# Performance work log

Measured on AMD Instinct MI355X. Metric: run time of the kernel, lower is better.

The kernel has to match this reference:

```python
import jax
import jax.numpy as jnp
from jax import lax

D_MODEL = 1024
BATCH = 8
SEQ = 2048
DEPTH = 1

GRID_W = 64
CTX_LEN = 256
POOL_GROUPS = 4
POOL_WINDOWS = (2, 4, 8, 16)
POOL_WIDTH = D_MODEL // 2
POOL_GROUP_DIM = POOL_WIDTH // POOL_GROUPS
RET_HEADS = 8
RET_QK_DIM = D_MODEL // 16
RET_V_DIM = D_MODEL // 8
RET_QK_WIDTH = RET_HEADS * RET_QK_DIM
RET_V_WIDTH = RET_HEADS * RET_V_DIM
RET_CHUNK = 128
K_SCALE = RET_QK_DIM ** -0.5
ROPE_BASE = 10000.0
D_FF = ((8 * D_MODEL + 3 * 256 - 1) // (3 * 256)) * 256
EPS = 1e-6

P_OFF = 0
Q_OFF = P_OFF + POOL_WIDTH
K_OFF = Q_OFF + RET_QK_WIDTH
V_OFF = K_OFF + RET_QK_WIDTH
G_OFF = V_OFF + RET_V_WIDTH
GA_OFF = G_OFF + RET_V_WIDTH
GB_OFF = GA_OFF + D_MODEL
IN_WIDTH = GB_OFF + D_MODEL


def rms_norm(x, gain):
    xf = x.astype(jnp.float32)
    y = xf * lax.rsqrt(jnp.mean(xf * xf, axis=-1, keepdims=True) + EPS)
    return (y * gain.astype(jnp.float32)).astype(x.dtype)


def modulate(h, shift, scale):
    return h * (1.0 + scale) + shift


def swiglu(h, w1, w3, w2):
    return (jax.nn.silu(h @ w1) * (h @ w3)) @ w2


def centred_box_mean(u, window, axis):
    n = u.shape[axis]
    cs = jnp.cumsum(u.astype(jnp.float32), axis=axis)
    pad = [(0, 0)] * u.ndim
    pad[axis] = (1, 0)
    cs = jnp.pad(cs, pad)
    pos = jnp.arange(n)
    lo = jnp.clip(pos - window // 2, 0, n)
    hi = jnp.clip(pos + (window - window // 2), 0, n)
    total = jnp.take(cs, hi, axis=axis) - jnp.take(cs, lo, axis=axis)
    shape = [1] * u.ndim
    shape[axis] = n
    count = (hi - lo).astype(jnp.float32).reshape(shape)
    return (total / count).astype(u.dtype)


def pool_mixer(u, rows, w_pool, pool_scale):
    B, L, _ = u.shape
    groups = jnp.split(u, POOL_GROUPS, axis=-1)
    diffs = []
    for g, w in enumerate(POOL_WINDOWS):
        ug = groups[g]
        if rows is None:
            m = centred_box_mean(ug, w, 1)
        else:
            grid = ug.reshape(B, rows, GRID_W, POOL_GROUP_DIM)
            m = centred_box_mean(centred_box_mean(grid, w, 2), w, 1).reshape(B, L, POOL_GROUP_DIM)
        diffs.append(m - ug)
    d = jnp.stack(diffs, axis=2)
    y = jnp.einsum('blgc,gcd->blgd', d, w_pool)
    return y.reshape(B, L, POOL_WIDTH) * pool_scale


def rope_2d(length, dtype):
    t = jnp.arange(length)
    row = (t // GRID_W).astype(jnp.float32)
    col = (t % GRID_W).astype(jnp.float32)
    n_freq = RET_QK_DIM // 4
    inv_freq = ROPE_BASE ** (-jnp.arange(n_freq, dtype=jnp.float32) / n_freq)
    ang = jnp.concatenate([row[:, None] * inv_freq, col[:, None] * inv_freq], axis=-1)
    return jnp.cos(ang).astype(dtype), jnp.sin(ang).astype(dtype)


def apply_rope(t, cos, sin):
    half = t.shape[-1] // 2
    t1, t2 = t[..., :half], t[..., half:]
    cos = cos[None, :, None, :]
    sin = sin[None, :, None, :]
    return jnp.concatenate([t1 * cos - t2 * sin, t1 * sin + t2 * cos], axis=-1)


def chunk_retention(q, k, v, log_gamma, s0, include_diag):
    B, L, H, _ = q.shape
    Dv = v.shape[-1]
    C = RET_CHUNK
    n = L // C
    lg = log_gamma.astype(jnp.float32)
    idx = jnp.arange(C, dtype=jnp.float32)
    diff = idx[:, None] - idx[None, :]
    keep = (diff >= 0) if include_diag else (diff > 0)
    intra = jnp.where(keep[None], jnp.exp(lg[:, None, None] * jnp.maximum(diff, 0.0)[None]), 0.0).astype(q.dtype)
    q_dec = jnp.exp(lg[:, None] * (idx + 1.0)).astype(q.dtype)
    k_dec = jnp.exp(lg[:, None] * (C - 1.0 - idx)).astype(q.dtype)
    c_dec = jnp.exp(lg * C).astype(q.dtype)

    def to_chunks(t):
        return t.reshape(B, n, C, H, t.shape[-1]).transpose(1, 0, 3, 2, 4)

    def step(state, chunk):
        qi, ki, vi = chunk
        scores = jnp.einsum('bhqd,bhkd->bhqk', qi, ki) * intra[None]
        out = (jnp.einsum('bhqk,bhkv->bhqv', scores, vi)
               + jnp.einsum('bhqd,bhdv->bhqv', qi * q_dec[None, :, :, None], state))
        state = (state * c_dec[None, :, None, None]
                 + jnp.einsum('bhkd,bhkv->bhdv', ki * k_dec[None, :, :, None], vi))
        return state, out

    _, out = lax.scan(step, s0, (to_chunks(q), to_chunks(k), to_chunks(v)))
    return out.transpose(1, 0, 3, 2, 4).reshape(B, L, H, Dv)


def bidir_retention(q, k, v, lg_f, lg_b, s_f, s_b):
    y_f = chunk_retention(q, k, v, lg_f, s_f, True)
    y_b = chunk_retention(jnp.flip(q, 1), jnp.flip(k, 1), jnp.flip(v, 1), lg_b, s_b, False)
    return y_f + jnp.flip(y_b, 1)


def context_final_states(k, v, lg_f, lg_b):
    Lc = k.shape[1]
    pos = jnp.arange(Lc, dtype=jnp.float32)
    w_f = jnp.exp(lg_f.astype(jnp.float32)[:, None] * (Lc - 1.0 - pos)).astype(k.dtype)
    w_b = jnp.exp(lg_b.astype(jnp.float32)[:, None] * pos).astype(k.dtype)
    s_f = jnp.einsum('hl,blhd,blhv->bhdv', w_f, k, v)
    s_b = jnp.einsum('hl,blhd,blhv->bhdv', w_b, k, v)
    return s_f, s_b


def head_group_norm(y, gain):
    B, L, H, Dv = y.shape
    yf = y.astype(jnp.float32)
    mu = jnp.mean(yf, axis=-1, keepdims=True)
    var = jnp.mean(jnp.square(yf - mu), axis=-1, keepdims=True)
    yn = ((yf - mu) * lax.rsqrt(var + EPS)).reshape(B, L, H * Dv)
    return (yn * gain.astype(jnp.float32)).astype(y.dtype)


def token_mixers(z, rows, rope, s_f, s_b, lg_f, lg_b, w_pool, pool_scale, gn_w, w_pa, w_rb, w_o):
    B, L, _ = z.shape
    u = z[..., P_OFF:Q_OFF]
    q = z[..., Q_OFF:K_OFF].reshape(B, L, RET_HEADS, RET_QK_DIM)
    k = z[..., K_OFF:V_OFF].reshape(B, L, RET_HEADS, RET_QK_DIM) * K_SCALE
    v = z[..., V_OFF:G_OFF].reshape(B, L, RET_HEADS, RET_V_DIM)
    g = z[..., G_OFF:GA_OFF]
    gate_a = jax.nn.sigmoid(z[..., GA_OFF:GB_OFF])
    gate_b = jax.nn.sigmoid(z[..., GB_OFF:IN_WIDTH])
    branch_a = pool_mixer(u, rows, w_pool, pool_scale) @ w_pa
    if rope is not None:
        q = apply_rope(q, rope[0], rope[1])
        k = apply_rope(k, rope[0], rope[1])
    y = bidir_retention(q, k, v, lg_f, lg_b, s_f, s_b)
    y = head_group_norm(y, gn_w) * jax.nn.silu(g)
    branch_b = y @ w_rb
    return (gate_a * branch_a + gate_b * branch_b) @ w_o


def setup_inputs(seed: int = 0) -> dict:
    key = jax.random.key(seed)
    ks = jax.random.split(key, 21)

    def nrm(k, shape, scale):
        return jax.random.normal(k, shape, jnp.float32) * scale

    decay_logit = jnp.log(2.0 ** (5.0 + jnp.arange(RET_HEADS, dtype=jnp.float32)) - 1.0)
    return {
        'x': nrm(ks[0], (BATCH, SEQ, D_MODEL), 1.0),
        'c': nrm(ks[1], (BATCH, D_MODEL), 1.0),
        'ctx': nrm(ks[2], (BATCH, CTX_LEN, D_MODEL), 1.0),
        'c_ctx': nrm(ks[3], (D_MODEL,), 1.0),
        'w_ada': nrm(ks[4], (DEPTH, D_MODEL, 6 * D_MODEL), 0.5 * D_MODEL ** -0.5),
        'b_ada': nrm(ks[5], (DEPTH, 6 * D_MODEL), 0.01),
        'norm_mix': 1.0 + nrm(ks[6], (DEPTH, D_MODEL), 0.05),
        'norm_ffn': 1.0 + nrm(ks[7], (DEPTH, D_MODEL), 0.05),
        'w_in': nrm(ks[8], (DEPTH, D_MODEL, IN_WIDTH), D_MODEL ** -0.5),
        'w_pool': nrm(ks[9], (DEPTH, POOL_GROUPS, POOL_GROUP_DIM, POOL_GROUP_DIM), POOL_GROUP_DIM ** -0.5),
        'pool_scale': 1.0 + nrm(ks[10], (DEPTH, POOL_WIDTH), 0.1),
        'ret_decay_f': decay_logit + nrm(ks[11], (DEPTH, RET_HEADS), 0.1),
        'ret_decay_b': decay_logit + nrm(ks[12], (DEPTH, RET_HEADS), 0.1),
        'ret_gn_w': 1.0 + nrm(ks[13], (DEPTH, RET_V_WIDTH), 0.05),
        'w_pa': nrm(ks[14], (DEPTH, POOL_WIDTH, D_MODEL), POOL_WIDTH ** -0.5),
        'w_rb': nrm(ks[15], (DEPTH, RET_V_WIDTH, D_MODEL), RET_V_WIDTH ** -0.5),
        'w_o': nrm(ks[16], (DEPTH, D_MODEL, D_MODEL), D_MODEL ** -0.5),
        'w_ff1': nrm(ks[17], (DEPTH, D_MODEL, D_FF), D_MODEL ** -0.5),
        'w_ff3': nrm(ks[18], (DEPTH, D_MODEL, D_FF), D_MODEL ** -0.5),
        'w_ff2': nrm(ks[19], (DEPTH, D_FF, D_MODEL), D_FF ** -0.5),
        'norm_final': 1.0 + nrm(ks[20], (D_MODEL,), 0.05),
    }


def reference(x, c, ctx, c_ctx, w_ada, b_ada, norm_mix, norm_ffn, w_in, w_pool, pool_scale,
              ret_decay_f, ret_decay_b, ret_gn_w, w_pa, w_rb, w_o, w_ff1, w_ff3, w_ff2, norm_final):
    B, L, _ = x.shape
    rows = L // GRID_W
    rope = rope_2d(L, x.dtype)
    silu_c = jax.nn.silu(c)
    silu_cc = jax.nn.silu(c_ctx)
    for l in range(DEPTH):
        update_ctx = l < DEPTH - 1
        mod = silu_c @ w_ada[l] + b_ada[l]
        sh_m, sc_m, g_m, sh_f, sc_f, g_f = [m[:, None, :] for m in jnp.split(mod, 6, axis=-1)]
        mod_c = silu_cc @ w_ada[l] + b_ada[l]
        shc_m, scc_m, gc_m, shc_f, scc_f, gc_f = jnp.split(mod_c, 6, axis=-1)
        lg_f = jax.nn.log_sigmoid(ret_decay_f[l])
        lg_b = jax.nn.log_sigmoid(ret_decay_b[l])
        mixer_params = (lg_f, lg_b, w_pool[l], pool_scale[l], ret_gn_w[l], w_pa[l], w_rb[l], w_o[l])

        hc = modulate(rms_norm(ctx, norm_mix[l]), shc_m, scc_m)
        if update_ctx:
            zc = hc @ w_in[l]
            kc_raw, vc_raw = zc[..., K_OFF:V_OFF], zc[..., V_OFF:G_OFF]
        else:
            kvc = hc @ w_in[l][:, K_OFF:G_OFF]
            kc_raw, vc_raw = kvc[..., :RET_QK_WIDTH], kvc[..., RET_QK_WIDTH:]
        Lc = ctx.shape[1]
        kc = kc_raw.reshape(B, Lc, RET_HEADS, RET_QK_DIM) * K_SCALE
        vc = vc_raw.reshape(B, Lc, RET_HEADS, RET_V_DIM)
        s_f, s_b = context_final_states(kc, vc, lg_f, lg_b)

        h = modulate(rms_norm(x, norm_mix[l]), sh_m, sc_m)
        x = x + g_m * token_mixers(h @ w_in[l], rows, rope, s_f, s_b, *mixer_params)
        h = modulate(rms_norm(x, norm_ffn[l]), sh_f, sc_f)
        x = x + g_f * swiglu(h, w_ff1[l], w_ff3[l], w_ff2[l])

        if update_ctx:
            zero_state = jnp.zeros((B, RET_HEADS, RET_QK_DIM, RET_V_DIM), ctx.dtype)
            ctx = ctx + gc_m * token_mixers(zc, None, None, zero_state, zero_state, *mixer_params)
            hc = modulate(rms_norm(ctx, norm_ffn[l]), shc_f, scc_f)
            ctx = ctx + gc_f * swiglu(hc, w_ff1[l], w_ff3[l], w_ff2[l])
    return rms_norm(x, norm_final)
```

## Files before the change

### kernel.hip

```cpp
#include <hip/hip_runtime.h>
#include <hip/hip_cooperative_groups.h>
#include <cstdio>
#include <cstdint>
namespace cg = cooperative_groups;

#ifndef MK_PER_PHASE
#define MK_PER_PHASE 0
#endif

namespace pg8 {
#define PG8_LAS __attribute__((address_space(3)))
typedef unsigned short bf16_t;
typedef short bf16x8 __attribute__((ext_vector_type(8)));
typedef float f32x4 __attribute__((ext_vector_type(4)));
typedef unsigned u32x4 __attribute__((ext_vector_type(4)));
constexpr int BM = 256, BK = 64, HALF = 128, HTB = HALF * BK * 2  , STAGE_BYTES = 8 * HTB, NXCD = 8, WGM = 8;

__host__ __device__ __forceinline__ int lds_byte(int r, int c) { const int st = (r >> 4) * 2 + (c >> 5), rr = r & 15, cc = c & 31, ob = rr * 64 + cc * 2; return st * 1024 + (ob ^ (((ob >> 9) & 1) << 5)); }
__host__ __device__ __forceinline__ void stage_rc(int b, int& R, int& C) { const int st = b / 1024, sb = b % 1024, swz = sb ^ (((sb >> 9) & 1) << 5); R = (st >> 1) * 16 + swz / 64; C = (st & 1) * 32 + (swz % 64) / 2; }
__host__ __device__ __forceinline__ int perm32(int rho) { const int n = rho >> 4, i = rho & 15; return 8 * (i >> 2) + 4 * n + (i & 3); }

struct Unit { int pm, pn, g; };
struct Gemm { const bf16_t* A; const bf16_t* Bt; const bf16_t* A2; const bf16_t* Bt2; int K;
    __device__ __forceinline__ const char* abase(const Unit& u) const { return (const char*)(u.g ? A2 : A) + (size_t)u.pm * (size_t)(2 * HALF) * K * 2; }
// ... 118 lines not shown
                    for (int n = 0; n < 2; ++n) acc[a][b][m][n] = (f32x4){0.f, 0.f, 0.f, 0.f};
        cur = nxt; cA = nA; cB = nB; ++ui;
        if constexpr (ALIGN_EPI) { if (wr == 1) PG8_BAR; }
    }
    PG8_WAIT_V(0);
    if constexpr (!ALIGN_EPI) { if (wr == 0) PG8_BAR; }
    PG8_BAR;
    if constexpr (Epi::AFTER_DRAIN) { E.fused(acc, cur, wr, wc, fr, fq, lds, wid, lane); S.done(cur); }
#undef PG8_SA
#undef PG8_SB
#undef PG8_STAGE
#undef PG8_LDA
#undef PG8_LDB
#undef PG8_MMA
#undef PG8_WAIT_V
#undef PG8_WAIT_L
#undef PG8_BAR
#undef PG8_SCHED
}
}

using pg8::f32x4; using pg8::bf16x8; using pg8::u32x4; using pg8::Unit;
#define LAS __attribute__((address_space(3)))
typedef unsigned short bf16;
typedef unsigned u32x2 __attribute__((ext_vector_type(2)));
typedef float f32x2_t __attribute__((ext_vector_type(2)));
typedef __bf16 bf16x2_t __attribute__((ext_vector_type(2)));
#define LDS_WAIT() asm volatile("s_waitcnt lgkmcnt(0)" ::: "memory")

constexpr int NWAVES = 8, NTHR = 512;
constexpr int DM = 1024, NB = 8, SL = 2048, MT = NB * SL, LCX = 256, MCX = NB * LCX;
constexpr int INW = 5632, DFF = 2816, PWD = 512, NH = 8, DK = 64, DV = 128;
constexpr int Q_OFF = 512, K_OFF = 1024, V_OFF = 1536, G_OFF = 2560, GA_OFF = 3584, GB_OFF = 4608;
constexpr int NPOS = 18, NCH = 16, MODW = 6 * DM, NKC = 4;
constexpr float EPS = 1e-6f, LOG2E = 1.4426950408889634f;
constexpr int LDS_BYTES = 147456;
constexpr int NPHASE = 12;
#ifndef MK_REPS
#define MK_REPS {1,1,1,1,1,1,1,1,1,1,1,1}
#endif
__device__ constexpr int REPS[NPHASE] = MK_REPS;

constexpr size_t MiB = 1u << 20;
constexpr size_t WS_W13 = 1 * MiB, WS_W2 = 12 * MiB, WS_WCOMB = 17 * MiB + MiB / 2, WS_WRB = 18 * MiB + MiB / 2, WS_WO = 20 * MiB + MiB / 2;
constexpr size_t WS_MODP = 22 * MiB + MiB / 2, WS_MOD = 23 * MiB + MiB / 2, WS_Z = 24 * MiB, WS_SA = 200 * MiB, WS_END = 256 * MiB;
constexpr size_t WS_WIN = WS_SA, WS_H = WS_SA + 11 * MiB, WS_HC = WS_SA + 43 * MiB, WS_ZC = WS_SA + 47 * MiB;
constexpr size_t WS_D = WS_SA, WS_ST = WS_SA + 16 * MiB, WS_MERGED = WS_SA + 16 * MiB, WS_H2 = WS_SA, WS_HMID = WS_Z;
static_assert(WS_ZC + (size_t)MCX * 1536 * 2 <= WS_END && WS_ST + (size_t)64 * 16 * 16384 * 2 <= WS_END && WS_Z + (size_t)MT * INW * 2 <= WS_SA, "ws map");
static_assert((size_t)NKC * 9 * MODW * 4 <= MiB && (size_t)64 * NPOS * 16384 * 2 <= (size_t)MT * DM * 4, "ws map 2");

__device__ __forceinline__ unsigned pk2(float lo, float hi) { f32x2_t v = {lo, hi}; bf16x2_t b = __builtin_convertvector(v, bf16x2_t); return __builtin_bit_cast(unsigned, b); }
__device__ __forceinline__ bf16 f2bf(float f) { return (bf16)(pk2(f, 0.f) & 0xffffu); }
__device__ __forceinline__ float bflo(unsigned u) { return __uint_as_float(u << 16); }
__device__ __forceinline__ float bfhi(unsigned u) { return __uint_as_float(u & 0xffff0000u); }
__device__ __forceinline__ float bf1(bf16 v) { return __uint_as_float((unsigned)v << 16); }
__device__ __forceinline__ float wave_sum(float v) {
#pragma unroll
    for (int o = 1; o < 64; o <<= 1) v += __shfl_xor(v, o);
    return v;
}
__device__ __forceinline__ float sigmoid_(float x) { return __builtin_amdgcn_rcpf(1.f + __builtin_amdgcn_exp2f(-x * LOG2E)); }
__device__ __forceinline__ float silu_(float x) { return x * sigmoid_(x); }
__device__ __forceinline__ float ex2(float x) { return __builtin_amdgcn_exp2f(x); }
__device__ __forceinline__ float log2_sigmoid(float x) { return -log1pf(expf(-x)) * LOG2E; }
__device__ __forceinline__ void unpack8(const u32x4 r, float (&f)[8]) {
    f[0] = bflo(r.x); f[1] = bfhi(r.x); f[2] = bflo(r.y); f[3] = bfhi(r.y); f[4] = bflo(r.z); f[5] = bfhi(r.z); f[6] = bflo(r.w); f[7] = bfhi(r.w);
}
__device__ __forceinline__ u32x4 pack8(const float (&f)[8]) { u32x4 o; o.x = pk2(f[0], f[1]); o.y = pk2(f[2], f[3]); o.z = pk2(f[4], f[5]); o.w = pk2(f[6], f[7]); return o; }

struct EpiZ {
    static constexpr bool PERM = true, AFTER_DRAIN = false;
    bf16* Z; bf16* ZC;
    __device__ __forceinline__ void operator()(const f32x4 (&acc)[2][2][4][2], const Unit& u, int wr, int wc, int fr, int fq) const {
        bf16* base = u.g ? ZC : Z; const int ldc = u.g ? 1536 : INW; const bool sig = (u.g == 0) && (u.pn >= GA_OFF / 256);
        const int row0 = u.pm * 256 + wr * 64 + fr, col0 = u.pn * 256 + wc * 32 + 8 * fq;
#pragma unroll
        for (int ai = 0; ai < 2; ++ai)
#pragma unroll
            for (int m = 0; m < 4; ++m) { bf16* rowp = base + (size_t)(row0 + ai * 128 + m * 16) * ldc + col0;
#pragma unroll
                for (int bj = 0; bj < 2; ++bj) { f32x4 v0 = acc[ai][bj][m][0], v1 = acc[ai][bj][m][1];
                    if (sig) {
#pragma unroll
                        for (int e = 0; e < 4; ++e) { v0[e] = sigmoid_(v0[e]); v1[e] = sigmoid_(v1[e]); } }
                    u32x4 w; w.x = pk2(v0[0], v0[1]); w.y = pk2(v0[2], v0[3]); w.z = pk2(v1[0], v1[1]); w.w = pk2(v1[2], v1[3]);
                    *(u32x4*)(rowp + bj * 128) = w; } }
    }
};
template <bool ADD> struct EpiGate {
    static constexpr bool PERM = true, AFTER_DRAIN = false;
    const bf16* Z; int goff; bf16* O;
    __device__ __forceinline__ void operator()(const f32x4 (&acc)[2][2][4][2], const Unit& u, int wr, int wc, int fr, int fq) const {
        const int row0 = u.pm * 256 + wr * 64 + fr, col0 = u.pn * 256 + wc * 32 + 8 * fq;
#pragma unroll
        for (int ai = 0; ai < 2; ++ai)
#pragma unroll
            for (int m = 0; m < 4; ++m) { const size_t row = (size_t)(row0 + ai * 128 + m * 16);
#pragma unroll
                for (int bj = 0; bj < 2; ++bj) { const int col = col0 + bj * 128;
                    float gt[8], o[8]; unpack8(*(const u32x4*)(Z + row * INW + goff + col), gt);
                    if (ADD) unpack8(*(const u32x4*)(O + row * DM + col), o);
#pragma unroll
                    for (int e = 0; e < 8; ++e) { const float a = acc[ai][bj][m][e >> 2][e & 3]; o[e] = ADD ? (o[e] + gt[e] * a) : (gt[e] * a); }
                    *(u32x4*)(O + row * DM + col) = pack8(o); } }
    }
};
struct EpiRes {
    static constexpr bool PERM = true, AFTER_DRAIN = false;
    const float* base; float* out; const float* mod; int goff;
    __device__ __forceinline__ void operator()(const f32x4 (&acc)[2][2][4][2], const Unit& u, int wr, int wc, int fr, int fq) const {
        const int row0 = u.pm * 256 + wr * 64 + fr, col0 = u.pn * 256 + wc * 32 + 8 * fq, b = u.pm >> 3;
        const float* gp = mod + (size_t)b * MODW + goff + col0;
        f32x4 gv[2][2];
#pragma unroll
        for (int bj = 0; bj < 2; ++bj)
#pragma unroll
            for (int n = 0; n < 2; ++n) gv[bj][n] = *(const f32x4*)(gp + bj * 128 + 4 * n);
#pragma unroll
        for (int ai = 0; ai < 2; ++ai)
#pragma unroll
            for (int m = 0; m < 4; ++m) { const size_t ro = (size_t)(row0 + ai * 128 + m * 16) * DM + col0;
#pragma unroll
                for (int bj = 0; bj < 2; ++bj)
#pragma unroll
                    for (int n = 0; n < 2; ++n) { const f32x4 bv = *(const f32x4*)(base + ro + bj * 128 + 4 * n);
                        *(f32x4*)(out + ro + bj * 128 + 4 * n) = bv + gv[bj][n] * acc[ai][bj][m][n]; } }
    }
};
struct EpiSwiglu {
    static constexpr bool PERM = true, AFTER_DRAIN = false;
    bf16* O;
    __device__ __forceinline__ void operator()(const f32x4 (&acc)[2][2][4][2], const Unit& u, int wr, int wc, int fr, int fq) const {
        const int row0 = u.pm * 256 + wr * 64 + fr, col0 = u.pn * 128 + wc * 32 + 8 * fq;
#pragma unroll
        for (int ai = 0; ai < 2; ++ai)
#pragma unroll
            for (int m = 0; m < 4; ++m) { float o[8];
#pragma unroll
                for (int e = 0; e < 8; ++e) o[e] = silu_(acc[ai][0][m][e >> 2][e & 3]) * acc[ai][1][m][e >> 2][e & 3];
                *(u32x4*)(O + (size_t)(row0 + ai * 128 + m * 16) * DFF + col0) = pack8(o); }
    }
};

__device__ __forceinline__ void transpose_item(const float* __restrict__ W, int K, int N, bf16* WT, int mode, LAS float* scr, int item, int lane) {
    const int nblk = N / 32, kb = item / nblk, nb = item % nblk, k0 = 64 * kb, n0 = 32 * nb;
#pragma unroll 8
    for (int i = 0; i < 32; ++i) { const int kk = 2 * i + (lane >> 5); scr[kk * 33 + (lane & 31)] = W[(size_t)(k0 + kk) * N + n0 + (lane & 31)]; }
    LDS_WAIT(); asm volatile("" ::: "memory");
    const int c = lane & 7;
    const int drow0 = (mode == 0) ? n0 : (256 * (n0 >> 7) + (n0 & 127) + (mode == 2 ? 128 : 0));
#pragma unroll
    for (int j = 0; j < 4; ++j) { const int n = (lane >> 3) + 8 * j; const LAS float* s = scr + (8 * c) * 33 + n;
        u32x4 o; o.x = pk2(s[0 * 33], s[1 * 33]); o.y = pk2(s[2 * 33], s[3 * 33]); o.z = pk2(s[4 * 33], s[5 * 33]); o.w = pk2(s[6 * 33], s[7 * 33]);
        *(u32x4*)(WT + (size_t)(drow0 + n) * K + k0 + 8 * c) = o; }
    LDS_WAIT(); asm volatile("" ::: "memory");
}
__device__ __forceinline__ void wcomb_item(const float* __restrict__ w_pool, const float* __restrict__ pscale, const float* __restrict__ w_pa, bf16* WcT, int item, int lane) {
    const int g = item >> 6, n0 = (item & 63) * 16;
    float a0[16], a1[16];
#pragma unroll
    for (int n = 0; n < 16; ++n) { a0[n] = 0.f; a1[n] = 0.f; }
    const float* p0 = w_pool + ((size_t)(g * 128 + lane)) * 128; const float* p1 = p0 + 64 * 128;
    for (int d4 = 0; d4 < 32; ++d4) {
        const f32x4 x0 = *(const f32x4*)(p0 + 4 * d4), x1 = *(const f32x4*)(p1 + 4 * d4);
#pragma unroll
        for (int dd = 0; dd < 4; ++dd) { const int d = g * 128 + 4 * d4 + dd; const float ps = pscale[d]; const float* wp = w_pa + (size_t)d * DM + n0;
#pragma unroll
            for (int n = 0; n < 16; ++n) { const float bb = wp[n] * ps; a0[n] += x0[dd] * bb; a1[n] += x1[dd] * bb; } }
    }
#pragma unroll
    for (int n = 0; n < 16; ++n) { WcT[(size_t)(n0 + n) * PWD + g * 128 + lane] = f2bf(a0[n]); WcT[(size_t)(n0 + n) * PWD + g * 128 + 64 + lane] = f2bf(a1[n]); }
}
__device__ __forceinline__ void ada_item(const float* __restrict__ cnd, const float* __restrict__ cctx, const float* __restrict__ w_ada, float* MODP, int item, int lane) {
    const int cb = item % 96, kc = item / 96, col = cb * 64 + lane;
    float acc[9];
#pragma unroll
    for (int b = 0; b < 9; ++b) acc[b] = 0.f;
    for (int sub = 0; sub < 4; ++sub) {
        const int kb = kc * 256 + sub * 64;
        float sv[9];
#pragma unroll
        for (int b = 0; b < 9; ++b) { const float x = (b < 8) ? cnd[b * DM + kb + lane] : cctx[kb + lane]; sv[b] = x / (1.f + expf(-x)); }
        const float* wp = w_ada + (size_t)kb * MODW + col;
#pragma unroll
        for (int kk = 0; kk < 64; ++kk) { const float w = wp[(size_t)kk * MODW];
#pragma unroll
            for (int b = 0; b < 9; ++b) acc[b] += __int_as_float(__builtin_amdgcn_readlane(__float_as_int(sv[b]), kk)) * w; }
    }
#pragma unroll
    for (int b = 0; b < 9; ++b) MODP[((size_t)kc * 9 + b) * MODW + col] = acc[b];
}

__device__ __forceinline__ void p1_norm(const float* __restrict__ x, const float* __restrict__ ctx, const float* __restrict__ gain, const float* __restrict__ b_ada, const float* MODP,
                                         bf16* H, bf16* HC, int gw, int NGW, int lane) {
    const int total = MT + MCX, per = (total + NGW - 1) / NGW, r0 = gw * per, r1 = (r0 + per < total) ? r0 + per : total;
    int curb = -1; f32x4 gs[4], sh[4];
    for (int r = r0; r < r1; ++r) {
        const int b = (r < MT) ? (r >> 11) : 8;
        if (b != curb) { curb = b;
#pragma unroll
            for (int j = 0; j < 4; ++j) { const int col = 4 * lane + 256 * j;
                f32x4 s = *(const f32x4*)(b_ada + col), c = *(const f32x4*)(b_ada + DM + col);
#pragma unroll
                for (int kc = 0; kc < NKC; ++kc) { s += *(const f32x4*)(MODP + ((size_t)kc * 9 + b) * MODW + col); c += *(const f32x4*)(MODP + ((size_t)kc * 9 + b) * MODW + DM + col); }
                const f32x4 g = *(const f32x4*)(gain + col);
                sh[j] = s; gs[j] = g * (c + 1.0f); } }
        const float* src = (r < MT) ? x + (size_t)r * DM : ctx + (size_t)(r - MT) * DM;
        bf16* dst = (r < MT) ? H + (size_t)r * DM : HC + (size_t)(r - MT) * DM;
        f32x4 v[4]; float ss = 0.f;
#pragma unroll
        for (int j = 0; j < 4; ++j) { v[j] = *(const f32x4*)(src + 4 * lane + 256 * j); ss += (v[j].x * v[j].x + v[j].y * v[j].y) + (v[j].z * v[j].z + v[j].w * v[j].w); }
        const float rstd = rsqrtf(wave_sum(ss) * (1.f / DM) + EPS);
#pragma unroll
        for (int j = 0; j < 4; ++j) { const f32x4 o = v[j] * rstd * gs[j] + sh[j]; u32x2 w; w.x = pk2(o.x, o.y); w.y = pk2(o.z, o.w); *(u32x2*)(dst + 4 * lane + 256 * j) = w; }
    }
}
__device__ __forceinline__ void p8_norm(const float* x1, const float* __restrict__ gain, const float* MOD, bf16* H2, int gw, int NGW, int lane) {
    const int per = (MT + NGW - 1) / NGW, r0 = gw * per, r1 = (r0 + per < MT) ? r0 + per : MT;
    int curb = -1; f32x4 gs[4], sh[4];
    for (int r = r0; r < r1; ++r) {
        const int b = r >> 11;
        if (b != curb) { curb = b;
#pragma unroll
            for (int j = 0; j < 4; ++j) { const int col = 4 * lane + 256 * j;
                const f32x4 s = *(const f32x4*)(MOD + (size_t)b * MODW + 3 * DM + col), c = *(const f32x4*)(MOD + (size_t)b * MODW + 4 * DM + col), g = *(const f32x4*)(gain + col);
                sh[j] = s; gs[j] = g * (c + 1.0f); } }
        const float* src = x1 + (size_t)r * DM; bf16* dst = H2 + (size_t)r * DM;
        f32x4 v[4]; float ss = 0.f;
#pragma unroll
        for (int j = 0; j < 4; ++j) { v[j] = *(const f32x4*)(src + 4 * lane + 256 * j); ss += (v[j].x * v[j].x + v[j].y * v[j].y) + (v[j].z * v[j].z + v[j].w * v[j].w); }
        const float rstd = rsqrtf(wave_sum(ss) * (1.f / DM) + EPS);
#pragma unroll
        for (int j = 0; j < 4; ++j) { const f32x4 o = v[j] * rstd * gs[j] + sh[j]; u32x2 w; w.x = pk2(o.x, o.y); w.y = pk2(o.z, o.w); *(u32x2*)(dst + 4 * lane + 256 * j) = w; }
    }
}
__device__ __forceinline__ void p11_norm(float* out, const float* __restrict__ gain, int gw, int NGW, int lane) {
    f32x4 g[4];
#pragma unroll
    for (int j = 0; j < 4; ++j) g[j] = *(const f32x4*)(gain + 4 * lane + 256 * j);
    for (int r = gw; r < MT; r += NGW) {
        float* p = out + (size_t)r * DM;
        f32x4 v[4]; float ss = 0.f;
#pragma unroll
        for (int j = 0; j < 4; ++j) { v[j] = *(const f32x4*)(p + 4 * lane + 256 * j); ss += (v[j].x * v[j].x + v[j].y * v[j].y) + (v[j].z * v[j].z + v[j].w * v[j].w); }
        const float rstd = rsqrtf(wave_sum(ss) * (1.f / DM) + EPS);
#pragma unroll
        for (int j = 0; j < 4; ++j) *(f32x4*)(p + 4 * lane + 256 * j) = v[j] * rstd * g[j];
    }
}

__device__ __forceinline__ int vt_off(int v, int j) { return v * 272 + ((((j >> 3) ^ (v >> 3)) & 15) << 4) + (j & 7) * 2; }
__device__ __forceinline__ void stage_vt(LAS unsigned char* vt, const bf16* vbase, int ld, int tid) {
    const int vseg = tid & 15, j0 = (tid >> 4) * 4;
    u32x4 r[4];
#pragma unroll
    for (int jj = 0; jj < 4; ++jj) r[jj] = *(const u32x4*)(vbase + (size_t)(j0 + jj) * ld + vseg * 8);
#pragma unroll
    for (int e2 = 0; e2 < 4; ++e2) {
        const unsigned a0 = r[0][e2], a1 = r[1][e2], a2 = r[2][e2], a3 = r[3][e2];
        u32x2 lo, hi; lo.x = (a0 & 0xffffu) | (a1 << 16); lo.y = (a2 & 0xffffu) | (a3 << 16); hi.x = (a0 >> 16) | (a1 & 0xffff0000u); hi.y = (a2 >> 16) | (a3 & 0xffff0000u);
        const int v = vseg * 8 + 2 * e2;
        *(LAS u32x2*)(vt + vt_off(v, j0)) = lo; *(LAS u32x2*)(vt + vt_off(v + 1, j0)) = hi;
    }
}
__device__ __forceinline__ void rope_cs(int tok, int f, float& cs, float& sn) {
    const float pos = (float)((f < 16) ? (tok >> 6) : (tok & 63));
    const float ang = pos * ex2(-(float)(f & 15) * 0.8304820237218406f);
    cs = __cosf(ang); sn = __sinf(ang);
}
__device__ __forceinline__ void a_item(LAS unsigned char* lds, const bf16* Z, const bf16* ZC, bf16* AT, float lgf2, float lgb2, int b, int h, int pos, int tid, int wave, int lane) {
    LAS unsigned char* Vt = lds; LAS unsigned char* Kt = lds + 34816;
    const bool lat = pos >= 2; const int c = pos - 2;
    const bf16* kbase = lat ? Z + ((size_t)b * SL + c * 128) * INW + K_OFF + h * DK : ZC + ((size_t)b * LCX + pos * 128) * 1536 + h * DK;
    const bf16* vbase = lat ? Z + ((size_t)b * SL + c * 128) * INW + V_OFF + h * DV : ZC + ((size_t)b * LCX + pos * 128) * 1536 + 512 + h * DV;
    const int ld = lat ? INW : 1536;
    stage_vt(Vt, vbase, ld, tid);
    if (tid < 256) {
        const int tt = tid & 127, dir = tid >> 7, ds = tt & 3, j0 = (tt >> 2) * 4, d0 = ds * 8;
        const float lg2 = dir ? lgb2 : lgf2;
        unsigned p1[8][2], p2[8][2];
// ... 225 lines not shown
struct Args { const float* in[21]; float* out; unsigned char* ws; int ph_lo, ph_hi; };
__global__ void __launch_bounds__(NTHR) mk_fwd(Args args) {
    extern __shared__ __attribute__((aligned(16))) unsigned char lds_raw[];
    LAS unsigned char* lds = (LAS unsigned char*)lds_raw;
    cg::grid_group grid = cg::this_grid();
    const int tid = threadIdx.x, lane = tid & 63, wave = __builtin_amdgcn_readfirstlane(tid >> 6);
    const int G = gridDim.x, bx = blockIdx.x, gw = bx * NWAVES + wave, NGW = G * NWAVES;
    const float* x = args.in[0]; const float* cnd = args.in[1]; const float* ctx = args.in[2]; const float* cctx = args.in[3];
    const float* w_ada = args.in[4]; const float* b_ada = args.in[5]; const float* norm_mix = args.in[6]; const float* norm_ffn = args.in[7];
    const float* w_in = args.in[8]; const float* w_pool = args.in[9]; const float* pscale = args.in[10]; const float* dec_f = args.in[11]; const float* dec_b = args.in[12];
    const float* gn_w = args.in[13]; const float* w_pa = args.in[14]; const float* w_rb = args.in[15]; const float* w_o = args.in[16];
    const float* w_ff1 = args.in[17]; const float* w_ff3 = args.in[18]; const float* w_ff2 = args.in[19]; const float* norm_final = args.in[20];
    float* out = args.out; unsigned char* ws = args.ws;
    bf16* W13T = (bf16*)(ws + WS_W13); bf16* W2T = (bf16*)(ws + WS_W2); bf16* WcT = (bf16*)(ws + WS_WCOMB); bf16* WrbT = (bf16*)(ws + WS_WRB); bf16* WoT = (bf16*)(ws + WS_WO);
    float* MODP = (float*)(ws + WS_MODP); float* MOD = (float*)(ws + WS_MOD);
    bf16* Z = (bf16*)(ws + WS_Z); bf16* WinT = (bf16*)(ws + WS_WIN); bf16* H = (bf16*)(ws + WS_H); bf16* HC = (bf16*)(ws + WS_HC); bf16* ZC = (bf16*)(ws + WS_ZC);
    bf16* Db = (bf16*)(ws + WS_D); bf16* ST = (bf16*)(ws + WS_ST); bf16* MG = (bf16*)(ws + WS_MERGED); bf16* H2 = (bf16*)(ws + WS_H2); bf16* HMID = (bf16*)(ws + WS_HMID);
    bf16* AT = (bf16*)out; bf16* YN = (bf16*)out;
    const int lo = args.ph_lo, hi = args.ph_hi;
    const bool one_launch = (hi - lo) > 1;
    volatile LAS unsigned* xst = (volatile LAS unsigned*)(lds + LDS_BYTES - 64);
    unsigned* xbar = (unsigned*)ws;
    if (one_launch) {
        if (tid == 0) { xst[0] = 0u; xst[1] = 0u; }
        if (bx == 0) for (int i = tid; i < XCD_BAR_WORDS; i += NTHR) __hip_atomic_store(xbar + i, 0u, __ATOMIC_RELAXED, __HIP_MEMORY_SCOPE_AGENT);
        __syncthreads();
    }
    XcdBarrier xb; xb.bar = xbar; xb.x = 0; xb.st = xst;
#define IN(k) (lo <= (k) && (k) < hi)
#define SEAM(k) do { if (IN(k) && IN((k) + 1)) { if ((k) == 0) { grid.sync(); xb = xcd_barrier_post(xbar, xst); } else xcd_barrier(xb); } } while (0)

    if (IN(0)) for (int rep_ = 0; rep_ < REPS[0]; ++rep_) {
        LAS float* scr = (LAS float*)(lds + wave * 16384);
        constexpr int I_ADA = 96 * NKC, I_WC = 256, I_IN = (DM / 64) * (INW / 32), I_F1 = (DM / 64) * (DFF / 32), I_F2 = (DFF / 64) * (DM / 32), I_SQ = (DM / 64) * (DM / 32);
        constexpr int NIT = I_ADA + I_WC + I_IN + 2 * I_F1 + I_F2 + 2 * I_SQ;
        for (int it = gw; it < NIT; it += NGW) {
            int r = it;
            if (r < I_ADA) { ada_item(cnd, cctx, w_ada, MODP, r, lane); continue; } r -= I_ADA;
            if (r < I_WC) { wcomb_item(w_pool, pscale, w_pa, WcT, r, lane); continue; } r -= I_WC;
            if (r < I_IN) { transpose_item(w_in, DM, INW, WinT, 0, scr, r, lane); continue; } r -= I_IN;
            if (r < I_F1) { transpose_item(w_ff1, DM, DFF, W13T, 1, scr, r, lane); continue; } r -= I_F1;
            if (r < I_F1) { transpose_item(w_ff3, DM, DFF, W13T, 2, scr, r, lane); continue; } r -= I_F1;
            if (r < I_F2) { transpose_item(w_ff2, DFF, DM, W2T, 0, scr, r, lane); continue; } r -= I_F2;
            if (r < I_SQ) { transpose_item(w_rb, DM, DM, WrbT, 0, scr, r, lane); continue; } r -= I_SQ;
            transpose_item(w_o, DM, DM, WoT, 0, scr, r, lane);
        }
    }
    SEAM(0);
    if (IN(1)) for (int rep_ = 0; rep_ < REPS[1]; ++rep_) {
        p1_norm(x, ctx, norm_mix, b_ada, MODP, H, HC, gw, NGW, lane);
        for (int i = bx * NTHR + tid; i < 9 * MODW; i += G * NTHR) { float s = b_ada[i % MODW];
#pragma unroll
            for (int kc = 0; kc < NKC; ++kc) s += MODP[(size_t)kc * 9 * MODW + i];
            MOD[i] = s; }
    }
    SEAM(1);
    if (IN(2)) for (int rep_ = 0; rep_ < REPS[2]; ++rep_) {
        pg8::Gemm g{H, WinT, HC, WinT + (size_t)K_OFF * DM, DM}; pg8::StaticOrder S; S.init(MT, INW, G, bx, MCX, 1536);
        EpiZ E{Z, ZC};
        pg8::gemm_phase<EpiZ, pg8::StaticOrder, true, true>(lds, g, S, E);
    }
    SEAM(2);
    if (IN(3)) for (int rep_ = 0; rep_ < REPS[3]; ++rep_) {
        constexpr int N_A = NB * NH * NPOS, N_P = NB * 4 * 32 * 2;
        for (int it = bx; it < N_A + N_P; it += G) {
            if (it < N_A) { const int bh = it / NPOS, pos = it % NPOS, b = bh >> 3, h = bh & 7;
                a_item(lds, Z, ZC, AT, log2_sigmoid(dec_f[h]), log2_sigmoid(dec_b[h]), b, h, pos, tid, wave, lane); }
            else { const int r_ = it - N_A, g = 3 - (r_ >> 9), rem = r_ & 511, b = rem >> 6, rr = (rem >> 1) & 31, chh = rem & 1;
                pool_item(lds, Z, Db, b, g, rr, chh, tid); }
        }
    }
    SEAM(3);
    if (IN(4)) for (int rep_ = 0; rep_ < REPS[4]; ++rep_) {
        for (int it = bx; it < NB * NH * 4; it += G) { const int bh = it >> 2, q = it & 3, h = bh & 7;
            scan_item(AT, ST, log2_sigmoid(dec_f[h]), log2_sigmoid(dec_b[h]), bh, q, tid); }
    }
    SEAM(4);
    if (IN(5)) for (int rep_ = 0; rep_ < REPS[5]; ++rep_) {
        for (int it = bx; it < NB * NH * NCH; it += G) { const int bh = it >> 4, c = it & 15, b = bh >> 3, h = bh & 7;
            r3_item(lds, Z, ST, YN, gn_w, log2_sigmoid(dec_f[h]), log2_sigmoid(dec_b[h]), b, h, c, tid, wave, lane); }
    }
    SEAM(5);
    if (IN(6)) for (int rep_ = 0; rep_ < REPS[6]; ++rep_) {
        { pg8::Gemm g{Db, WcT, Db, WcT, PWD}; pg8::StaticOrder S; S.init(MT, DM, G, bx); EpiGate<false> E{Z, GA_OFF, MG};
          pg8::gemm_phase<EpiGate<false>, pg8::StaticOrder, true, true>(lds, g, S, E); }
        { pg8::Gemm g{YN, WrbT, YN, WrbT, DM}; pg8::StaticOrder S; S.init(MT, DM, G, bx); EpiGate<true> E{Z, GB_OFF, MG};
          pg8::gemm_phase<EpiGate<true>, pg8::StaticOrder, true, true>(lds, g, S, E); }
    }
    SEAM(6);
    if (IN(7)) for (int rep_ = 0; rep_ < REPS[7]; ++rep_) {
        pg8::Gemm g{MG, WoT, MG, WoT, DM}; pg8::StaticOrder S; S.init(MT, DM, G, bx); EpiRes E{x, out, MOD, 2 * DM};
        pg8::gemm_phase<EpiRes, pg8::StaticOrder, true, true>(lds, g, S, E);
    }
    SEAM(7);
    if (IN(8)) for (int rep_ = 0; rep_ < REPS[8]; ++rep_) p8_norm(out, norm_ffn, MOD, H2, gw, NGW, lane);
    SEAM(8);
    if (IN(9)) for (int rep_ = 0; rep_ < REPS[9]; ++rep_) {
        pg8::Gemm g{H2, W13T, H2, W13T, DM}; pg8::StaticOrder S; S.init(MT, 2 * DFF, G, bx); EpiSwiglu E{HMID};
        pg8::gemm_phase<EpiSwiglu, pg8::StaticOrder, true, true>(lds, g, S, E);
    }
    SEAM(9);
    if (IN(10)) for (int rep_ = 0; rep_ < REPS[10]; ++rep_) {
        pg8::Gemm g{HMID, W2T, HMID, W2T, DFF}; pg8::StaticOrder S; S.init(MT, DM, G, bx); EpiRes E{out, out, MOD, 5 * DM};
        pg8::gemm_phase<EpiRes, pg8::StaticOrder, true, true>(lds, g, S, E);
    }
    SEAM(10);
    if (IN(11)) p11_norm(out, norm_final, gw, NGW, lane);
#undef IN
#undef SEAM
}

extern "C" void kernel_launch(void* const* d_in, const int* in_sizes, int n_in, void* d_out, int out_size, void* d_ws, size_t ws_size, hipStream_t stream) {
    static int grid = 0;
    if (grid == 0) {
        if (n_in != 21 || out_size != MT * DM || ws_size < WS_END) { fprintf(stderr, "kernel_launch: unexpected problem (n_in %d, out %d, ws %zu)\n", n_in, out_size, ws_size); grid = -1; return; }
        int dev = 0, cus = 0, per_cu = 0;
        (void)hipGetDevice(&dev); (void)hipDeviceGetAttribute(&cus, hipDeviceAttributeMultiprocessorCount, dev);
        if (hipFuncSetAttribute((const void*)mk_fwd, hipFuncAttributeMaxDynamicSharedMemorySize, LDS_BYTES) != hipSuccess) { fprintf(stderr, "kernel_launch: hipFuncSetAttribute failed\n"); grid = -1; return; }
        if (hipOccupancyMaxActiveBlocksPerMultiprocessor(&per_cu, (const void*)mk_fwd, NTHR, LDS_BYTES) != hipSuccess || per_cu < 1) per_cu = 1;
        (void)hipGetLastError();
        if (cus <= 0) cus = 256;
        grid = cus * per_cu;
    }
    if (grid < 0) return;
    Args a{};
    for (int i = 0; i < 21; ++i) a.in[i] = (const float*)d_in[i];
    a.out = (float*)d_out; a.ws = (unsigned char*)d_ws;
#if MK_PER_PHASE
// ... 9 lines not shown
```

Baseline: 975.2 us.

## Batch loads ahead of use in epilogues, norms, and weight-prep items

```diff
diff --git a/kernel.hip b/kernel.hip
--- a/kernel.hip
+++ b/kernel.hip
@@ -174,7 +174,7 @@
 constexpr int DM = 1024, NB = 8, SL = 2048, MT = NB * SL, LCX = 256, MCX = NB * LCX;
 constexpr int INW = 5632, DFF = 2816, PWD = 512, NH = 8, DK = 64, DV = 128;
 constexpr int Q_OFF = 512, K_OFF = 1024, V_OFF = 1536, G_OFF = 2560, GA_OFF = 3584, GB_OFF = 4608;
-constexpr int NPOS = 18, NCH = 16, MODW = 6 * DM, NKC = 4;
+constexpr int NPOS = 18, NCH = 16, MODW = 6 * DM, NKC = 16;
 constexpr float EPS = 1e-6f, LOG2E = 1.4426950408889634f;
 constexpr int LDS_BYTES = 147456;
 constexpr int NPHASE = 12;
@@ -185,11 +185,11 @@
 
 constexpr size_t MiB = 1u << 20;
 constexpr size_t WS_W13 = 1 * MiB, WS_W2 = 12 * MiB, WS_WCOMB = 17 * MiB + MiB / 2, WS_WRB = 18 * MiB + MiB / 2, WS_WO = 20 * MiB + MiB / 2;
-constexpr size_t WS_MODP = 22 * MiB + MiB / 2, WS_MOD = 23 * MiB + MiB / 2, WS_Z = 24 * MiB, WS_SA = 200 * MiB, WS_END = 256 * MiB;
+constexpr size_t WS_MOD = 23 * MiB + MiB / 2, WS_Z = 24 * MiB, WS_MODP = WS_Z  , WS_SA = 200 * MiB, WS_END = 256 * MiB;
 constexpr size_t WS_WIN = WS_SA, WS_H = WS_SA + 11 * MiB, WS_HC = WS_SA + 43 * MiB, WS_ZC = WS_SA + 47 * MiB;
 constexpr size_t WS_D = WS_SA, WS_ST = WS_SA + 16 * MiB, WS_MERGED = WS_SA + 16 * MiB, WS_H2 = WS_SA, WS_HMID = WS_Z;
 static_assert(WS_ZC + (size_t)MCX * 1536 * 2 <= WS_END && WS_ST + (size_t)64 * 16 * 16384 * 2 <= WS_END && WS_Z + (size_t)MT * INW * 2 <= WS_SA, "ws map");
-static_assert((size_t)NKC * 9 * MODW * 4 <= MiB && (size_t)64 * NPOS * 16384 * 2 <= (size_t)MT * DM * 4, "ws map 2");
+static_assert((size_t)64 * NPOS * 16384 * 2 <= (size_t)MT * DM * 4, "ws map 2");
 
 __device__ __forceinline__ unsigned pk2(float lo, float hi) { f32x2_t v = {lo, hi}; bf16x2_t b = __builtin_convertvector(v, bf16x2_t); return __builtin_bit_cast(unsigned, b); }
 __device__ __forceinline__ bf16 f2bf(float f) { return (bf16)(pk2(f, 0.f) & 0xffffu); }
@@ -235,16 +235,22 @@
     __device__ __forceinline__ void operator()(const f32x4 (&acc)[2][2][4][2], const Unit& u, int wr, int wc, int fr, int fq) const {
         const int row0 = u.pm * 256 + wr * 64 + fr, col0 = u.pn * 256 + wc * 32 + 8 * fq;
 #pragma unroll
-        for (int ai = 0; ai < 2; ++ai)
-#pragma unroll
-            for (int m = 0; m < 4; ++m) { const size_t row = (size_t)(row0 + ai * 128 + m * 16);
-#pragma unroll
-                for (int bj = 0; bj < 2; ++bj) { const int col = col0 + bj * 128;
-                    float gt[8], o[8]; unpack8(*(const u32x4*)(Z + row * INW + goff + col), gt);
-                    if (ADD) unpack8(*(const u32x4*)(O + row * DM + col), o);
-#pragma unroll
-                    for (int e = 0; e < 8; ++e) { const float a = acc[ai][bj][m][e >> 2][e & 3]; o[e] = ADD ? (o[e] + gt[e] * a) : (gt[e] * a); }
-                    *(u32x4*)(O + row * DM + col) = pack8(o); } }
+        for (int ai = 0; ai < 2; ++ai) {
+            u32x4 gt[4][2], ov[4][2];
+#pragma unroll
+            for (int m = 0; m < 4; ++m)
+#pragma unroll
+                for (int bj = 0; bj < 2; ++bj) { const size_t row = (size_t)(row0 + ai * 128 + m * 16); const int col = col0 + bj * 128;
+                    gt[m][bj] = *(const u32x4*)(Z + row * INW + goff + col); if (ADD) ov[m][bj] = *(const u32x4*)(O + row * DM + col); }
+#pragma unroll
+            for (int m = 0; m < 4; ++m)
+#pragma unroll
+                for (int bj = 0; bj < 2; ++bj) { const size_t row = (size_t)(row0 + ai * 128 + m * 16); const int col = col0 + bj * 128;
+                    float g[8], o[8]; unpack8(gt[m][bj], g); if (ADD) unpack8(ov[m][bj], o);
+#pragma unroll
+                    for (int e = 0; e < 8; ++e) { const float a = acc[ai][bj][m][e >> 2][e & 3]; o[e] = ADD ? (o[e] + g[e] * a) : (g[e] * a); }
+                    *(u32x4*)(O + row * DM + col) = pack8(o); }
+        }
     }
 };
 struct EpiRes {
@@ -259,14 +265,21 @@
 #pragma unroll
             for (int n = 0; n < 2; ++n) gv[bj][n] = *(const f32x4*)(gp + bj * 128 + 4 * n);
 #pragma unroll
-        for (int ai = 0; ai < 2; ++ai)
-#pragma unroll
-            for (int m = 0; m < 4; ++m) { const size_t ro = (size_t)(row0 + ai * 128 + m * 16) * DM + col0;
+        for (int ai = 0; ai < 2; ++ai) {
+            f32x4 bv[4][2][2];
+#pragma unroll
+            for (int m = 0; m < 4; ++m)
 #pragma unroll
                 for (int bj = 0; bj < 2; ++bj)
 #pragma unroll
-                    for (int n = 0; n < 2; ++n) { const f32x4 bv = *(const f32x4*)(base + ro + bj * 128 + 4 * n);
-                        *(f32x4*)(out + ro + bj * 128 + 4 * n) = bv + gv[bj][n] * acc[ai][bj][m][n]; } }
+                    for (int n = 0; n < 2; ++n) bv[m][bj][n] = *(const f32x4*)(base + (size_t)(row0 + ai * 128 + m * 16) * DM + col0 + bj * 128 + 4 * n);
+#pragma unroll
+            for (int m = 0; m < 4; ++m)
+#pragma unroll
+                for (int bj = 0; bj < 2; ++bj)
+#pragma unroll
+                    for (int n = 0; n < 2; ++n) *(f32x4*)(out + (size_t)(row0 + ai * 128 + m * 16) * DM + col0 + bj * 128 + 4 * n) = bv[m][bj][n] + gv[bj][n] * acc[ai][bj][m][n];
+        }
     }
 };
 struct EpiSwiglu {
@@ -286,8 +299,11 @@
 
 __device__ __forceinline__ void transpose_item(const float* __restrict__ W, int K, int N, bf16* WT, int mode, LAS float* scr, int item, int lane) {
     const int nblk = N / 32, kb = item / nblk, nb = item % nblk, k0 = 64 * kb, n0 = 32 * nb;
-#pragma unroll 8
-    for (int i = 0; i < 32; ++i) { const int kk = 2 * i + (lane >> 5); scr[kk * 33 + (lane & 31)] = W[(size_t)(k0 + kk) * N + n0 + (lane & 31)]; }
+    float tv[32];
+#pragma unroll
+    for (int i = 0; i < 32; ++i) tv[i] = W[(size_t)(k0 + 2 * i + (lane >> 5)) * N + n0 + (lane & 31)];
+#pragma unroll
+    for (int i = 0; i < 32; ++i) scr[(2 * i + (lane >> 5)) * 33 + (lane & 31)] = tv[i];
     LDS_WAIT(); asm volatile("" ::: "memory");
     const int c = lane & 7;
     const int drow0 = (mode == 0) ? n0 : (256 * (n0 >> 7) + (n0 & 127) + (mode == 2 ? 128 : 0));
@@ -298,96 +314,113 @@
     LDS_WAIT(); asm volatile("" ::: "memory");
 }
 __device__ __forceinline__ void wcomb_item(const float* __restrict__ w_pool, const float* __restrict__ pscale, const float* __restrict__ w_pa, bf16* WcT, int item, int lane) {
-    const int g = item >> 6, n0 = (item & 63) * 16;
-    float a0[16], a1[16];
-#pragma unroll
-    for (int n = 0; n < 16; ++n) { a0[n] = 0.f; a1[n] = 0.f; }
-    const float* p0 = w_pool + ((size_t)(g * 128 + lane)) * 128; const float* p1 = p0 + 64 * 128;
-    for (int d4 = 0; d4 < 32; ++d4) {
-        const f32x4 x0 = *(const f32x4*)(p0 + 4 * d4), x1 = *(const f32x4*)(p1 + 4 * d4);
-#pragma unroll
-        for (int dd = 0; dd < 4; ++dd) { const int d = g * 128 + 4 * d4 + dd; const float ps = pscale[d]; const float* wp = w_pa + (size_t)d * DM + n0;
-#pragma unroll
-            for (int n = 0; n < 16; ++n) { const float bb = wp[n] * ps; a0[n] += x0[dd] * bb; a1[n] += x1[dd] * bb; } }
-    }
-#pragma unroll
-    for (int n = 0; n < 16; ++n) { WcT[(size_t)(n0 + n) * PWD + g * 128 + lane] = f2bf(a0[n]); WcT[(size_t)(n0 + n) * PWD + g * 128 + 64 + lane] = f2bf(a1[n]); }
+    const int g = item >> 7, rem = item & 127, n = (rem >> 3) * 64 + lane, c0 = (rem & 7) * 16;
+    float wcol[128];
+#pragma unroll
+    for (int d = 0; d < 128; ++d) wcol[d] = w_pa[(size_t)(g * 128 + d) * DM + n];
+#pragma unroll
+    for (int d = 0; d < 128; ++d) wcol[d] *= pscale[g * 128 + d];
+    float res[16];
+#pragma unroll 2
+    for (int cc = 0; cc < 16; ++cc) { const float* wr = w_pool + (size_t)(g * 128 + c0 + cc) * 128; float a0 = 0.f, a1 = 0.f;
+#pragma unroll
+        for (int d = 0; d < 128; d += 2) { a0 += wr[d] * wcol[d]; a1 += wr[d + 1] * wcol[d + 1]; }
+        res[cc] = a0 + a1; }
+    u32x4 o0, o1; o0.x = pk2(res[0], res[1]); o0.y = pk2(res[2], res[3]); o0.z = pk2(res[4], res[5]); o0.w = pk2(res[6], res[7]);
+    o1.x = pk2(res[8], res[9]); o1.y = pk2(res[10], res[11]); o1.z = pk2(res[12], res[13]); o1.w = pk2(res[14], res[15]);
+    bf16* op = WcT + (size_t)n * PWD + g * 128 + c0; *(u32x4*)op = o0; *(u32x4*)(op + 8) = o1;
 }
 __device__ __forceinline__ void ada_item(const float* __restrict__ cnd, const float* __restrict__ cctx, const float* __restrict__ w_ada, float* MODP, int item, int lane) {
-    const int cb = item % 96, kc = item / 96, col = cb * 64 + lane;
-    float acc[9];
-#pragma unroll
-    for (int b = 0; b < 9; ++b) acc[b] = 0.f;
-    for (int sub = 0; sub < 4; ++sub) {
-        const int kb = kc * 256 + sub * 64;
-        float sv[9];
-#pragma unroll
-        for (int b = 0; b < 9; ++b) { const float x = (b < 8) ? cnd[b * DM + kb + lane] : cctx[kb + lane]; sv[b] = x / (1.f + expf(-x)); }
-        const float* wp = w_ada + (size_t)kb * MODW + col;
-#pragma unroll
-        for (int kk = 0; kk < 64; ++kk) { const float w = wp[(size_t)kk * MODW];
-#pragma unroll
-            for (int b = 0; b < 9; ++b) acc[b] += __int_as_float(__builtin_amdgcn_readlane(__float_as_int(sv[b]), kk)) * w; }
-    }
+    const int cb = item % 96, kc = item / 96, col = cb * 64 + lane, kb = kc * 64;
+    float wv[64];
+    const float* wp = w_ada + (size_t)kb * MODW + col;
+#pragma unroll
+    for (int kk = 0; kk < 64; ++kk) wv[kk] = wp[(size_t)kk * MODW];
+    float sv[9], acc[9];
+#pragma unroll
+    for (int b = 0; b < 9; ++b) { const float x = (b < 8) ? cnd[b * DM + kb + lane] : cctx[kb + lane]; sv[b] = x / (1.f + expf(-x)); acc[b] = 0.f; }
+#pragma unroll
+    for (int kk = 0; kk < 64; ++kk) {
+#pragma unroll
+        for (int b = 0; b < 9; ++b) acc[b] += __int_as_float(__builtin_amdgcn_readlane(__float_as_int(sv[b]), kk)) * wv[kk]; }
 #pragma unroll
     for (int b = 0; b < 9; ++b) MODP[((size_t)kc * 9 + b) * MODW + col] = acc[b];
 }
 
-__device__ __forceinline__ void p1_norm(const float* __restrict__ x, const float* __restrict__ ctx, const float* __restrict__ gain, const float* __restrict__ b_ada, const float* MODP,
-                                         bf16* H, bf16* HC, int gw, int NGW, int lane) {
-    const int total = MT + MCX, per = (total + NGW - 1) / NGW, r0 = gw * per, r1 = (r0 + per < total) ? r0 + per : total;
-    int curb = -1; f32x4 gs[4], sh[4];
-    for (int r = r0; r < r1; ++r) {
-        const int b = (r < MT) ? (r >> 11) : 8;
-        if (b != curb) { curb = b;
-#pragma unroll
-            for (int j = 0; j < 4; ++j) { const int col = 4 * lane + 256 * j;
-                f32x4 s = *(const f32x4*)(b_ada + col), c = *(const f32x4*)(b_ada + DM + col);
-#pragma unroll
-                for (int kc = 0; kc < NKC; ++kc) { s += *(const f32x4*)(MODP + ((size_t)kc * 9 + b) * MODW + col); c += *(const f32x4*)(MODP + ((size_t)kc * 9 + b) * MODW + DM + col); }
-                const f32x4 g = *(const f32x4*)(gain + col);
-                sh[j] = s; gs[j] = g * (c + 1.0f); } }
-        const float* src = (r < MT) ? x + (size_t)r * DM : ctx + (size_t)(r - MT) * DM;
-        bf16* dst = (r < MT) ? H + (size_t)r * DM : HC + (size_t)(r - MT) * DM;
-        f32x4 v[4]; float ss = 0.f;
-#pragma unroll
-        for (int j = 0; j < 4; ++j) { v[j] = *(const f32x4*)(src + 4 * lane + 256 * j); ss += (v[j].x * v[j].x + v[j].y * v[j].y) + (v[j].z * v[j].z + v[j].w * v[j].w); }
-        const float rstd = rsqrtf(wave_sum(ss) * (1.f / DM) + EPS);
-#pragma unroll
-        for (int j = 0; j < 4; ++j) { const f32x4 o = v[j] * rstd * gs[j] + sh[j]; u32x2 w; w.x = pk2(o.x, o.y); w.y = pk2(o.z, o.w); *(u32x2*)(dst + 4 * lane + 256 * j) = w; }
-    }
-}
-__device__ __forceinline__ void p8_norm(const float* x1, const float* __restrict__ gain, const float* MOD, bf16* H2, int gw, int NGW, int lane) {
-    const int per = (MT + NGW - 1) / NGW, r0 = gw * per, r1 = (r0 + per < MT) ? r0 + per : MT;
-    int curb = -1; f32x4 gs[4], sh[4];
-    for (int r = r0; r < r1; ++r) {
-        const int b = r >> 11;
-        if (b != curb) { curb = b;
-#pragma unroll
-            for (int j = 0; j < 4; ++j) { const int col = 4 * lane + 256 * j;
-                const f32x4 s = *(const f32x4*)(MOD + (size_t)b * MODW + 3 * DM + col), c = *(const f32x4*)(MOD + (size_t)b * MODW + 4 * DM + col), g = *(const f32x4*)(gain + col);
-                sh[j] = s; gs[j] = g * (c + 1.0f); } }
-        const float* src = x1 + (size_t)r * DM; bf16* dst = H2 + (size_t)r * DM;
-        f32x4 v[4]; float ss = 0.f;
-#pragma unroll
-        for (int j = 0; j < 4; ++j) { v[j] = *(const f32x4*)(src + 4 * lane + 256 * j); ss += (v[j].x * v[j].x + v[j].y * v[j].y) + (v[j].z * v[j].z + v[j].w * v[j].w); }
-        const float rstd = rsqrtf(wave_sum(ss) * (1.f / DM) + EPS);
-#pragma unroll
-        for (int j = 0; j < 4; ++j) { const f32x4 o = v[j] * rstd * gs[j] + sh[j]; u32x2 w; w.x = pk2(o.x, o.y); w.y = pk2(o.z, o.w); *(u32x2*)(dst + 4 * lane + 256 * j) = w; }
+template <int U> __device__ __forceinline__ void norm_rows_bf16(const float* src0, bf16* dst0, int r, int rend, int rstride, const f32x4 (&gs)[4], const f32x4 (&sh)[4], int lane) {
+    for (; r < rend; r += U * rstride) {
+        f32x4 v[U][4];
+#pragma unroll
+        for (int u = 0; u < U; ++u) if (r + u * rstride < rend) {
+#pragma unroll
+            for (int j = 0; j < 4; ++j) v[u][j] = *(const f32x4*)(src0 + (size_t)(r + u * rstride) * DM + 4 * lane + 256 * j); }
+#pragma unroll
+        for (int u = 0; u < U; ++u) if (r + u * rstride < rend) {
+            float ss = 0.f;
+#pragma unroll
+            for (int j = 0; j < 4; ++j) ss += (v[u][j].x * v[u][j].x + v[u][j].y * v[u][j].y) + (v[u][j].z * v[u][j].z + v[u][j].w * v[u][j].w);
+            const float rstd = rsqrtf(wave_sum(ss) * (1.f / DM) + EPS);
+            bf16* dst = dst0 + (size_t)(r + u * rstride) * DM;
+#pragma unroll
+            for (int j = 0; j < 4; ++j) { const f32x4 o = v[u][j] * rstd * gs[j] + sh[j]; u32x2 w; w.x = pk2(o.x, o.y); w.y = pk2(o.z, o.w); *(u32x2*)(dst + 4 * lane + 256 * j) = w; } }
+    }
+}
+__device__ __forceinline__ void p1_norm(LAS unsigned char* lds, const float* __restrict__ x, const float* __restrict__ ctx, const float* __restrict__ gain, const float* __restrict__ b_ada, const float* MODP,
+                                         bf16* H, bf16* HC, int bx, int G, int tid, int wave, int lane) {
+    LAS float* tab = (LAS float*)lds;
+    const int total = MT + MCX, per = (total + G - 1) / G, r1 = ((bx + 1) * per < total) ? (bx + 1) * per : total;
+    int r = bx * per;
+    while (r < r1) {
+        const int b = (r < MT) ? (r >> 11) : 8, bend = (b < 8) ? (b + 1) * SL : total, rend = (r1 < bend) ? r1 : bend;
+        {   const int col = 2 * tid; f32x2_t s = *(const f32x2_t*)(b_ada + col), c = *(const f32x2_t*)(b_ada + DM + col);
+#pragma unroll
+            for (int kc = 0; kc < NKC; ++kc) { s += *(const f32x2_t*)(MODP + ((size_t)kc * 9 + b) * MODW + col); c += *(const f32x2_t*)(MODP + ((size_t)kc * 9 + b) * MODW + DM + col); }
+            const f32x2_t g = *(const f32x2_t*)(gain + col);
+            tab[col] = g.x * (1.f + c.x); tab[col + 1] = g.y * (1.f + c.y); tab[DM + col] = s.x; tab[DM + col + 1] = s.y; }
+        __syncthreads();
+        f32x4 gs[4], sh[4];
+#pragma unroll
+        for (int j = 0; j < 4; ++j) { gs[j] = *(const LAS f32x4*)(tab + 4 * lane + 256 * j); sh[j] = *(const LAS f32x4*)(tab + DM + 4 * lane + 256 * j); }
+        if (b < 8) norm_rows_bf16<3>(x, H, r + wave, rend, NWAVES, gs, sh, lane);
+        else norm_rows_bf16<3>(ctx - (size_t)MT * DM, HC - (size_t)MT * DM, r + wave, rend, NWAVES, gs, sh, lane);
+        __syncthreads();
+        r = rend;
+    }
+}
+__device__ __forceinline__ void p8_norm(const float* x1, const float* __restrict__ gain, const float* MOD, bf16* H2, int bx, int G, int wave, int lane) {
+    const int per = (MT + G - 1) / G, r1 = ((bx + 1) * per < MT) ? (bx + 1) * per : MT;
+    int r = bx * per;
+    while (r < r1) {
+        const int b = r >> 11, bend = (b + 1) * SL, rend = (r1 < bend) ? r1 : bend;
+        f32x4 gs[4], sh[4];
+#pragma unroll
+        for (int j = 0; j < 4; ++j) { const int col = 4 * lane + 256 * j;
+            const f32x4 s = *(const f32x4*)(MOD + (size_t)b * MODW + 3 * DM + col), c = *(const f32x4*)(MOD + (size_t)b * MODW + 4 * DM + col), g = *(const f32x4*)(gain + col);
+            sh[j] = s; gs[j] = g * (c + 1.0f); }
+        norm_rows_bf16<4>(x1, H2, r + wave, rend, NWAVES, gs, sh, lane);
+        r = rend;
     }
 }
 __device__ __forceinline__ void p11_norm(float* out, const float* __restrict__ gain, int gw, int NGW, int lane) {
     f32x4 g[4];
 #pragma unroll
     for (int j = 0; j < 4; ++j) g[j] = *(const f32x4*)(gain + 4 * lane + 256 * j);
-    for (int r = gw; r < MT; r += NGW) {
-        float* p = out + (size_t)r * DM;
-        f32x4 v[4]; float ss = 0.f;
-#pragma unroll
-        for (int j = 0; j < 4; ++j) { v[j] = *(const f32x4*)(p + 4 * lane + 256 * j); ss += (v[j].x * v[j].x + v[j].y * v[j].y) + (v[j].z * v[j].z + v[j].w * v[j].w); }
-        const float rstd = rsqrtf(wave_sum(ss) * (1.f / DM) + EPS);
-#pragma unroll
-        for (int j = 0; j < 4; ++j) *(f32x4*)(p + 4 * lane + 256 * j) = v[j] * rstd * g[j];
+    constexpr int U = 4;
+    for (int r = gw; r < MT; r += U * NGW) {
+        f32x4 v[U][4];
+#pragma unroll
+        for (int u = 0; u < U; ++u) if (r + u * NGW < MT) {
+#pragma unroll
+            for (int j = 0; j < 4; ++j) v[u][j] = *(const f32x4*)(out + (size_t)(r + u * NGW) * DM + 4 * lane + 256 * j); }
+#pragma unroll
+        for (int u = 0; u < U; ++u) if (r + u * NGW < MT) {
+            float ss = 0.f;
+#pragma unroll
+            for (int j = 0; j < 4; ++j) ss += (v[u][j].x * v[u][j].x + v[u][j].y * v[u][j].y) + (v[u][j].z * v[u][j].z + v[u][j].w * v[u][j].w);
+            const float rstd = rsqrtf(wave_sum(ss) * (1.f / DM) + EPS);
+            float* p = out + (size_t)(r + u * NGW) * DM;
+#pragma unroll
+            for (int j = 0; j < 4; ++j) *(f32x4*)(p + 4 * lane + 256 * j) = v[u][j] * rstd * g[j]; }
     }
 }
 
@@ -679,7 +712,7 @@
 
     if (IN(0)) for (int rep_ = 0; rep_ < REPS[0]; ++rep_) {
         LAS float* scr = (LAS float*)(lds + wave * 16384);
-        constexpr int I_ADA = 96 * NKC, I_WC = 256, I_IN = (DM / 64) * (INW / 32), I_F1 = (DM / 64) * (DFF / 32), I_F2 = (DFF / 64) * (DM / 32), I_SQ = (DM / 64) * (DM / 32);
+        constexpr int I_ADA = 96 * NKC, I_WC = 512, I_IN = (DM / 64) * (INW / 32), I_F1 = (DM / 64) * (DFF / 32), I_F2 = (DFF / 64) * (DM / 32), I_SQ = (DM / 64) * (DM / 32);
         constexpr int NIT = I_ADA + I_WC + I_IN + 2 * I_F1 + I_F2 + 2 * I_SQ;
         for (int it = gw; it < NIT; it += NGW) {
             int r = it;
@@ -695,7 +728,7 @@
     }
     SEAM(0);
     if (IN(1)) for (int rep_ = 0; rep_ < REPS[1]; ++rep_) {
-        p1_norm(x, ctx, norm_mix, b_ada, MODP, H, HC, gw, NGW, lane);
+        p1_norm(lds, x, ctx, norm_mix, b_ada, MODP, H, HC, bx, G, tid, wave, lane);
         for (int i = bx * NTHR + tid; i < 9 * MODW; i += G * NTHR) { float s = b_ada[i % MODW];
 #pragma unroll
             for (int kc = 0; kc < NKC; ++kc) s += MODP[(size_t)kc * 9 * MODW + i];
@@ -740,7 +773,7 @@
         pg8::gemm_phase<EpiRes, pg8::StaticOrder, true, true>(lds, g, S, E);
     }
     SEAM(7);
-    if (IN(8)) for (int rep_ = 0; rep_ < REPS[8]; ++rep_) p8_norm(out, norm_ffn, MOD, H2, gw, NGW, lane);
+    if (IN(8)) for (int rep_ = 0; rep_ < REPS[8]; ++rep_) p8_norm(out, norm_ffn, MOD, H2, bx, G, wave, lane);
     SEAM(8);
     if (IN(9)) for (int rep_ = 0; rep_ < REPS[9]; ++rep_) {
         pg8::Gemm g{H2, W13T, H2, W13T, DM}; pg8::StaticOrder S; S.init(MT, 2 * DFF, G, bx); EpiSwiglu E{HMID};
```

Measured after the change: 897.1 us. 8.0% less time.
